# Kernel optimization log

Measured on AMD Instinct MI355X. Metric: run time of the kernel, lower is better.

## Reference

```python
import math
import jax, jax.numpy as jnp
from jax import lax
import numpy as np

D_MODEL = 1024
BATCH = 32
SEQ = 2048
DEPTH = 1
DEC_BATCH = 2
DEC_SEQ = 16384

GRID_W = 64
HEAD_DIM = 128
N_ATTN_HEADS = 4
N_KV_HEADS = 2
N_DN_HEADS = 4
DN_KDIM = 128
DN_VDIM = 128
DN_CONV_K = 5
CHUNK = 64
Q_BLOCK = 128
ROPE_THETA = 10000.0
D_FF = 2752
FFN_CONV_K = 3
EPS = 1e-6

ATTN_Q_W = N_ATTN_HEADS * HEAD_DIM
ATTN_KV_W = N_KV_HEADS * HEAD_DIM
DN_QK_W = N_DN_HEADS * DN_KDIM
DN_V_W = N_DN_HEADS * DN_VDIM
MIX_W = ATTN_Q_W + DN_V_W
IN_W = ATTN_Q_W + 2 * ATTN_KV_W + 2 * DN_QK_W + 2 * DN_V_W + 4 * N_DN_HEADS


def rms_norm(x, w):
    xf = x.astype(jnp.float32)
    y = xf * lax.rsqrt(jnp.mean(xf * xf, axis=-1, keepdims=True) + EPS)
    return (y * w.astype(jnp.float32)).astype(x.dtype)


def l2_norm(x):
    return x * lax.rsqrt(jnp.sum(x * x, axis=-1, keepdims=True) + EPS)


def centred_dwconv(x, w):
    K = w.shape[0]
    T = x.shape[1]
    pad = K // 2
    xp = jnp.pad(x, ((0, 0), (pad, pad), (0, 0)))
    out = xp[:, 0:T] * w[0]
    for j in range(1, K):
        out = out + xp[:, j:j + T] * w[j]
    return out


def _rope_1d(x, pos):
    d = x.shape[-1]
    inv = ROPE_THETA ** (-jnp.arange(0, d, 2, dtype=jnp.float32) / d)
    ang = pos.astype(jnp.float32)[:, None] * inv[None, :]
    cos, sin = jnp.cos(ang), jnp.sin(ang)
    x1, x2 = x[..., : d // 2], x[..., d // 2:]
    return jnp.concatenate([x1 * cos - x2 * sin, x2 * cos + x1 * sin], axis=-1)


def axial_rope(x):
    T = x.shape[2]
    rows_count = T // GRID_W
    rows = jnp.repeat(jnp.arange(rows_count, dtype=jnp.int32), GRID_W)
    cols = jnp.tile(jnp.arange(GRID_W, dtype=jnp.int32), rows_count)
    xf = x.astype(jnp.float32)
    h = x.shape[-1] // 2
    out = jnp.concatenate([_rope_1d(xf[..., :h], rows), _rope_1d(xf[..., h:], cols)], axis=-1)
    return out.astype(x.dtype)


def gqa_attention(q, k, v, q_norm_w, k_norm_w, out_norm_w):
    B, T, _ = q.shape
    G = N_ATTN_HEADS // N_KV_HEADS
    nb = T // Q_BLOCK
    q = rms_norm(q.reshape(B, T, N_ATTN_HEADS, HEAD_DIM), q_norm_w).transpose(0, 2, 1, 3)
    k = rms_norm(k.reshape(B, T, N_KV_HEADS, HEAD_DIM), k_norm_w).transpose(0, 2, 1, 3)
    v = v.reshape(B, T, N_KV_HEADS, HEAD_DIM).transpose(0, 2, 1, 3)
    q = axial_rope(q)
    k = axial_rope(k)
    qb = q.reshape(B, N_KV_HEADS, G, nb, Q_BLOCK, HEAD_DIM).transpose(3, 0, 1, 2, 4, 5)
    scale = HEAD_DIM ** -0.5

    def block(qblk):
        s = jnp.einsum('bkgqd,bksd->bkgqs', qblk, k, preferred_element_type=jnp.float32) * scale
        p = jax.nn.softmax(s, axis=-1)
        return jnp.einsum('bkgqs,bksd->bkgqd', p.astype(v.dtype), v)

    o = lax.map(block, qb)
    o = o.transpose(1, 0, 4, 2, 3, 5).reshape(B, T, N_ATTN_HEADS, HEAD_DIM)
    o = rms_norm(o, out_norm_w)
    return o.reshape(B, T, ATTN_Q_W)


def gated_delta_chunked(q, k, v, g, beta):
    B, H, T, dk = q.shape
    dv = v.shape[-1]
    N = T // CHUNK
    q = q.reshape(B, H, N, CHUNK, dk)
    k = k.reshape(B, H, N, CHUNK, dk)
    v = v.reshape(B, H, N, CHUNK, dv)
    beta = beta.reshape(B, H, N, CHUNK)
    g = jnp.cumsum(g.reshape(B, H, N, CHUNK), axis=-1)
    tril = jnp.tril(jnp.ones((CHUNK, CHUNK), dtype=bool))
    tril_strict = jnp.tril(jnp.ones((CHUNK, CHUNK), dtype=bool), -1)
    diff = g[..., :, None] - g[..., None, :]
    decay = jnp.where(tril, jnp.exp(jnp.minimum(diff, 0.0)), 0.0)
    kb = k * beta[..., None]
    vb = v * beta[..., None]
    L = jnp.where(tril_strict, jnp.einsum('bhncd,bhnsd->bhncs', kb, k) * decay, 0.0)
    a = jnp.eye(CHUNK, dtype=jnp.float32) + L
    rhs = jnp.concatenate([vb, kb * jnp.exp(g)[..., None]], axis=-1)
    sol = lax.linalg.triangular_solve(a, rhs, left_side=True, lower=True, unit_diagonal=True)
    u = sol[..., :dv]
    w = sol[..., dv:]
    attn = jnp.einsum('bhncd,bhnsd->bhncs', q, k) * decay
    qg = q * jnp.exp(g)[..., None]
    kdec = k * jnp.exp(g[..., -1:] - g)[..., None]
    glast = jnp.exp(g[..., -1])

    def step(S, xs):
        u_c, w_c, attn_c, qg_c, kdec_c, gl_c = xs
        v_new = u_c - jnp.einsum('bhcd,bhde->bhce', w_c, S)
        o_c = jnp.einsum('bhcd,bhde->bhce', qg_c, S) + jnp.einsum('bhcs,bhse->bhce', attn_c, v_new)
        S = S * gl_c[..., None, None] + jnp.einsum('bhcd,bhce->bhde', kdec_c, v_new)
        return S, o_c

    xs = (jnp.moveaxis(u, 2, 0), jnp.moveaxis(w, 2, 0), jnp.moveaxis(attn, 2, 0),
          jnp.moveaxis(qg, 2, 0), jnp.moveaxis(kdec, 2, 0), jnp.moveaxis(glast, 2, 0))
    S0 = jnp.zeros((B, H, dk, dv), jnp.float32)
    _, o = lax.scan(step, S0, xs)
    return jnp.moveaxis(o, 0, 2).reshape(B, H, T, dv)


def deltanet_mixer(q, k, v, z, a_f, a_b, b_f, b_b, conv_w, A_log_f, A_log_b, dt_bias_f, dt_bias_b, norm_w):
    B, T, _ = q.shape
    H = N_DN_HEADS
    qkv = jax.nn.silu(centred_dwconv(jnp.concatenate([q, k, v], axis=-1), conv_w))
    qkv = qkv.astype(jnp.float32)
    qh = qkv[..., :DN_QK_W].reshape(B, T, H, DN_KDIM).transpose(0, 2, 1, 3)
    kh = qkv[..., DN_QK_W:2 * DN_QK_W].reshape(B, T, H, DN_KDIM).transpose(0, 2, 1, 3)
    vh = qkv[..., 2 * DN_QK_W:].reshape(B, T, H, DN_VDIM).transpose(0, 2, 1, 3)
    qh = l2_norm(qh) * (DN_KDIM ** -0.5)
    kh = l2_norm(kh)

    def gates(a, b, A_log, dt_bias):
        a = a.astype(jnp.float32)
        g = -jnp.exp(A_log.astype(jnp.float32)) * jax.nn.softplus(a + dt_bias.astype(jnp.float32))
        beta = jax.nn.sigmoid(b.astype(jnp.float32))
        return g.transpose(0, 2, 1), beta.transpose(0, 2, 1)

    g_f, beta_f = gates(a_f, b_f, A_log_f, dt_bias_f)
    g_b, beta_b = gates(a_b, b_b, A_log_b, dt_bias_b)
    o_f = gated_delta_chunked(qh, kh, vh, g_f, beta_f)
    o_b = jnp.flip(gated_delta_chunked(jnp.flip(qh, 2), jnp.flip(kh, 2), jnp.flip(vh, 2),
                                       jnp.flip(g_b, 2), jnp.flip(beta_b, 2)), 2)
    o = (o_f + o_b).transpose(0, 2, 1, 3)
    o = rms_norm(o, norm_w) * jax.nn.silu(z.reshape(B, T, H, DN_VDIM).astype(jnp.float32))
    return o.reshape(B, T, DN_V_W).astype(q.dtype)


def encoder_layer(x, norm1_w, w_in, dn_conv_w, dn_A_log_f, dn_A_log_b, dn_dt_bias_f, dn_dt_bias_b,
                  dn_norm_w, attn_q_norm_w, attn_k_norm_w, attn_out_norm_w, w_out, norm2_w,
                  w_ffn_in, ffn_conv_w, ffn_conv_b, w_ffn_out):
    h = rms_norm(x, norm1_w)
    proj = h @ w_in
    sizes = [ATTN_Q_W, ATTN_KV_W, ATTN_KV_W, DN_QK_W, DN_QK_W, DN_V_W, DN_V_W,
             N_DN_HEADS, N_DN_HEADS, N_DN_HEADS, N_DN_HEADS]
    offsets = np.cumsum(sizes)[:-1].tolist()
    aq, ak, av, dq, dk, dv, dz, a_f, a_b, b_f, b_b = jnp.split(proj, offsets, axis=-1)
    attn_o = gqa_attention(aq, ak, av, attn_q_norm_w, attn_k_norm_w, attn_out_norm_w)
    dn_o = deltanet_mixer(dq, dk, dv, dz, a_f, a_b, b_f, b_b, dn_conv_w,
                          dn_A_log_f, dn_A_log_b, dn_dt_bias_f, dn_dt_bias_b, dn_norm_w)
    mix = jnp.concatenate([attn_o, dn_o.astype(attn_o.dtype)], axis=-1)
    x = x + mix @ w_out
    h = rms_norm(x, norm2_w)
    u = centred_dwconv(h @ w_ffn_in, ffn_conv_w) + ffn_conv_b
    gate, up = u[..., :D_FF], u[..., D_FF:]
    return x + (jax.nn.silu(gate) * up) @ w_ffn_out


def setup_inputs(seed: int = 0) -> dict:
    key = jax.random.key(seed)
    ks = jax.random.split(key, 24)
    f32 = jnp.float32
    L = DEPTH

    def nrm(k, shape, scale):
        return jax.random.normal(k, shape, f32) * scale

    def inv_softplus_dt(k):
        dt = jnp.exp(jax.random.uniform(k, (L, N_DN_HEADS), f32, math.log(1e-3), math.log(1e-1)))
        return dt + jnp.log(-jnp.expm1(-dt))

    return {
        "x_prompt": nrm(ks[0], (BATCH, SEQ, D_MODEL), 1.0),
        "x_sample": nrm(ks[1], (DEC_BATCH, DEC_SEQ, D_MODEL), 1.0),
        "norm1_w": 1.0 + nrm(ks[2], (L, D_MODEL), 0.02),
        "w_in": nrm(ks[3], (L, D_MODEL, IN_W), D_MODEL ** -0.5),
        "dn_conv_w": nrm(ks[4], (L, DN_CONV_K, 2 * DN_QK_W + DN_V_W), DN_CONV_K ** -0.5),
        "dn_A_log_f": jnp.log(jax.random.uniform(ks[5], (L, N_DN_HEADS), f32, 1.0, 16.0)),
        "dn_A_log_b": jnp.log(jax.random.uniform(ks[6], (L, N_DN_HEADS), f32, 1.0, 16.0)),
        "dn_dt_bias_f": inv_softplus_dt(ks[7]),
        "dn_dt_bias_b": inv_softplus_dt(ks[8]),
        "dn_norm_w": 1.0 + nrm(ks[9], (L, DN_VDIM), 0.02),
        "attn_q_norm_w": 1.0 + nrm(ks[10], (L, HEAD_DIM), 0.02),
        "attn_k_norm_w": 1.0 + nrm(ks[11], (L, HEAD_DIM), 0.02),
        "attn_out_norm_w": 1.0 + nrm(ks[12], (L, HEAD_DIM), 0.02),
        "w_out": nrm(ks[13], (L, MIX_W, D_MODEL), MIX_W ** -0.5),
        "norm2_w": 1.0 + nrm(ks[14], (L, D_MODEL), 0.02),
        "w_ffn_in": nrm(ks[15], (L, D_MODEL, 2 * D_FF), D_MODEL ** -0.5),
        "ffn_conv_w": nrm(ks[16], (L, FFN_CONV_K, 2 * D_FF), FFN_CONV_K ** -0.5),
        "ffn_conv_b": nrm(ks[17], (L, 2 * D_FF), 0.02),
        "w_ffn_out": nrm(ks[18], (L, D_FF, D_MODEL), D_FF ** -0.5),
    }


def reference(x_prompt, x_sample, norm1_w, w_in, dn_conv_w, dn_A_log_f, dn_A_log_b, dn_dt_bias_f,
              dn_dt_bias_b, dn_norm_w, attn_q_norm_w, attn_k_norm_w, attn_out_norm_w, w_out, norm2_w,
              w_ffn_in, ffn_conv_w, ffn_conv_b, w_ffn_out):
    def trunk(x):
        for l in range(DEPTH):
            x = encoder_layer(x, norm1_w[l], w_in[l], dn_conv_w[l], dn_A_log_f[l], dn_A_log_b[l],
                              dn_dt_bias_f[l], dn_dt_bias_b[l], dn_norm_w[l], attn_q_norm_w[l],
                              attn_k_norm_w[l], attn_out_norm_w[l], w_out[l], norm2_w[l],
                              w_ffn_in[l], ffn_conv_w[l], ffn_conv_b[l], w_ffn_out[l])
        return x

    y_prompt = trunk(x_prompt)
    y_sample = trunk(x_sample)
    return (y_prompt, y_sample)
```

## Files before the change

### kernel.hip

```cpp
#include <hip/hip_runtime.h>
#include <hip/hip_cooperative_groups.h>
#include <cstdio>
#include <cstdint>
#include <utility>
namespace cg = cooperative_groups;

typedef unsigned short bf16_t;
typedef short bf16x8 __attribute__((ext_vector_type(8)));
typedef short s16x4 __attribute__((ext_vector_type(4)));
typedef float f32x16 __attribute__((ext_vector_type(16)));
typedef float f32x4 __attribute__((ext_vector_type(4)));
typedef float f32x2 __attribute__((ext_vector_type(2)));
typedef unsigned u32x4 __attribute__((ext_vector_type(4)));
typedef unsigned u32x2 __attribute__((ext_vector_type(2)));
typedef __bf16 bfv2 __attribute__((ext_vector_type(2)));
#define DI __device__ __forceinline__
#define MFMA32(a, b, c) __builtin_amdgcn_mfma_f32_32x32x16_bf16((a), (b), (c), 0, 0, 0)

constexpr int M_TOK = 98304, MP = 65536, DM = 1024;
constexpr int INW = 3088, INWP = 3328, DFF = 2752, DFF2 = 5504, DFF2P = 5632;
constexpr int NTHR = 512;
constexpr size_t U1 = (size_t)M_TOK * 512 * 2;
constexpr int LDS_BYTES = 163840;
constexpr int NCHUNK = M_TOK / 64;
// ... 31 lines not shown
};

DI float bf2f(bf16_t v) { return __uint_as_float(((unsigned)v) << 16); }
DI unsigned cvtpk(float lo, float hi) { f32x2 v = {lo, hi}; bfv2 r = __builtin_convertvector(v, bfv2); return __builtin_bit_cast(unsigned, r); }
DI bf16_t f2bf(float x) { return (bf16_t)(cvtpk(x, 0.f) & 0xffffu); }
DI float bflo(unsigned w) { return __uint_as_float(w << 16); }
DI float bfhi(unsigned w) { return __uint_as_float(w & 0xffff0000u); }
DI int crow(int r, int hi) { return (r & 3) + 8 * (r >> 2) + 4 * hi; }
DI float silu_f(float v) { return v * __builtin_amdgcn_rcpf(1.f + __expf(-v)); }
DI const float* xrow(const Params& p, int m) { return m < MP ? p.x_prompt + (size_t)m * DM : p.x_sample + (size_t)(m - MP) * DM; }
DI void seq_of(int m, int& base, int& t, int& T) { if (m < MP) { base = m & ~2047; t = m & 2047; T = 2048; } else { int r = m - MP; base = MP + (r & ~16383); t = r & 16383; T = 16384; } }
DI bf16x8 pack8(const f32x16& x, int s) {
    u32x4 w = {cvtpk(x[8 * s], x[8 * s + 1]), cvtpk(x[8 * s + 2], x[8 * s + 3]), cvtpk(x[8 * s + 4], x[8 * s + 5]), cvtpk(x[8 * s + 6], x[8 * s + 7])};
    return __builtin_bit_cast(bf16x8, w);
}
DI bf16x8 ld2x64(const char* p0, const char* p1) { u32x2 a = *(const u32x2*)p0, b = *(const u32x2*)p1; u32x4 w = {a.x, a.y, b.x, b.y}; return __builtin_bit_cast(bf16x8, w); }

DI void transpose_w(const float* in, int K, int N, bf16_t* out, int Kpad, int tile, char* lds, const float* kscale = nullptr) {
    float* tl = (float*)lds;
    const int nkt = Kpad / 64, tid = threadIdx.x;
    const int k0 = (tile % nkt) * 64, n0 = (tile / nkt) * 64;
    __syncthreads();
#pragma unroll
    for (int i = 0; i < 8; ++i) { int nl = tid & 63, kl = (tid >> 6) + 8 * i; int n = n0 + nl; float v = (n < N && k0 + kl < K) ? in[(size_t)(k0 + kl) * N + n] : 0.f; if (kscale) v *= kscale[k0 + kl]; tl[kl * 65 + nl] = v; }
    __syncthreads();
#pragma unroll
    for (int i = 0; i < 8; ++i) { int kl = tid & 63, nl = (tid >> 6) + 8 * i; out[(size_t)(n0 + nl) * Kpad + k0 + kl] = f2bf(tl[kl * 65 + nl]); }
}

DI void rmsnorm_rows(const Params& p, bool from_out, const float* w, bf16_t* dst) {
    const int wid = threadIdx.x >> 6, lane = threadIdx.x & 63;
    const int gw = blockIdx.x * 8 + wid, nw = gridDim.x * 8;
    f32x4 wv[4];
#pragma unroll
    for (int i = 0; i < 4; ++i) wv[i] = *(const f32x4*)(w + i * 256 + lane * 4);
    for (int m0 = gw; m0 < M_TOK; m0 += 2 * nw) {
        f32x4 v[2][4];
#pragma unroll
        for (int q = 0; q < 2; ++q) {
            const int m = min(m0 + q * nw, M_TOK - 1);
            const float* src = from_out ? (const float*)(p.out + (size_t)m * DM) : xrow(p, m);
#pragma unroll
            for (int i = 0; i < 4; ++i) v[q][i] = *(const f32x4*)(src + i * 256 + lane * 4);
        }
#pragma unroll
        for (int q = 0; q < 2; ++q) {
            const int m = m0 + q * nw;
            float ss = 0.f;
#pragma unroll
            for (int i = 0; i < 4; ++i) ss += v[q][i][0] * v[q][i][0] + v[q][i][1] * v[q][i][1] + v[q][i][2] * v[q][i][2] + v[q][i][3] * v[q][i][3];
#pragma unroll
            for (int o = 32; o >= 1; o >>= 1) ss += __shfl_xor(ss, o);
            const float rs = rsqrtf(ss * (1.f / 1024.f) + 1e-6f);
            if (m < M_TOK) {
#pragma unroll
                for (int i = 0; i < 4; ++i) {
                    u32x2 o2 = {cvtpk(v[q][i][0] * rs * wv[i][0], v[q][i][1] * rs * wv[i][1]), cvtpk(v[q][i][2] * rs * wv[i][2], v[q][i][3] * rs * wv[i][3])};
                    *(u32x2*)(dst + (size_t)m * DM + i * 256 + lane * 4) = o2;
                }
            }
        }
    }
}

__device__ const double kInvFreq[32] = {1.0, 0.7498942093324559, 0.5623413251903491, 0.4216965034285822, 0.31622776601683794, 0.23713737056616552, 0.1778279410038923, 0.1333521432163324, 0.1, 0.07498942093324558, 0.05623413251903491, 0.042169650342858224, 0.03162277660168379, 0.023713737056616554, 0.01778279410038923, 0.01333521432163324, 0.01, 0.007498942093324558, 0.005623413251903491, 0.004216965034285823, 0.0031622776601683794, 0.0023713737056616554, 0.0017782794100389228, 0.001333521432163324, 0.001, 0.0007498942093324559, 0.0005623413251903491, 0.00042169650342858224, 0.00031622776601683794, 0.00023713737056616554, 0.00017782794100389227, 0.0001333521432163324};

DI void phase0(const Params& p, char* lds) {
    char* ws = p.ws;
    const int nt0 = 16 * (INWP / 64), nt1 = 16 * 16, nt2 = 16 * (DFF2P / 64), nt3 = (DFFP / 64) * 16;
    for (int t = blockIdx.x; t < nt0 + nt1 + nt2 + nt3; t += gridDim.x) {
        if (t < nt0) transpose_w(p.w_in, 1024, INW, (bf16_t*)(ws + OFF_WIN), 1024, t, lds);
        else if (t < nt0 + nt1) transpose_w(p.w_out, 1024, 1024, (bf16_t*)(ws + OFF_WOUT), 1024, t - nt0, lds);
        else if (t < nt0 + nt1 + nt2) transpose_w(p.w_ffn_in, 1024, DFF2, (bf16_t*)(ws + OFF_WFFI), 1024, t - nt0 - nt1, lds, p.norm2_w);
        else transpose_w(p.w_ffn_out, DFF, 1024, (bf16_t*)(ws + OFF_WFFO), DFFP, t - nt0 - nt1 - nt2, lds);
    }
    if (blockIdx.x == 0 && threadIdx.x < 32) {
        const double w = kInvFreq[threadIdx.x], w2 = w * w;
        double sn = 0.0, cs = 0.0, ts = w, tc = 1.0;
        for (int k = 0; k < 12; ++k) { sn += ts; cs += tc; tc = -tc * w2 / ((2 * k + 1) * (2 * k + 2)); ts = -ts * w2 / ((2 * k + 2) * (2 * k + 3)); }
        double c = 1.0, s = 0.0; float* tab = (float*)(ws + OFF_ROPE);
        for (int pos = 0; pos < 256; ++pos) { tab[(pos * 32 + threadIdx.x) * 2] = (float)c; tab[(pos * 32 + threadIdx.x) * 2 + 1] = (float)s; double c2 = c * cs - s * sn, s2 = s * cs + c * sn; c = c2; s = s2; }
    }
    if (blockIdx.x == 0 && threadIdx.x == 64) { atomicExch((unsigned*)(ws + OFF_CTR), 0u); }
    for (int i = blockIdx.x * NTHR + threadIdx.x; i < M_TOK; i += gridDim.x * NTHR) ((float*)(ws + OFF_SS))[i] = 0.f;
    rmsnorm_rows(p, false, p.norm1_w, (bf16_t*)p.out);
}

namespace pg8 {
#define PG8_LAS __attribute__((address_space(3)))
constexpr int BM = 256, BK = 64, HALF = 128, HTB = HALF * BK * 2, STAGE_BYTES = 8 * HTB;
DI int lds_byte(int r, int c) { const int st = (r >> 4) * 2 + (c >> 5), rr = r & 15, cc = c & 31, ob = rr * 64 + cc * 2; return st * 1024 + (ob ^ (((ob >> 9) & 1) << 5)); }
DI void stage_rc(int b, int& R, int& C) { const int st = b / 1024, sb = b % 1024, swz = sb ^ (((sb >> 9) & 1) << 5); R = (st >> 1) * 16 + swz / 64; C = (st & 1) * 32 + (swz % 64) / 2; }
DI int perm32(int rho) { const int n = rho >> 4, i = rho & 15; return 8 * (i >> 2) + 4 * n + (i & 3); }
struct Unit { int pm, pn; };
struct Gemm { const bf16_t* A; const bf16_t* Bt; int M, N, K; };
struct XcdOrder {
    int nN, mpx, bpx, xcd, loc, total;
    DI void init(int mt_cnt, int nN_) { nN = nN_; mpx = mt_cnt / 8; bpx = gridDim.x / 8; xcd = blockIdx.x % 8; loc = blockIdx.x / 8; total = mpx * nN; }
    DI bool next(int i, Unit& u) const {
        const int j = loc + i * bpx; if (j >= total) return false;
        const int grp = j / (4 * nN), rem = j % (4 * nN);
        u.pm = xcd * mpx + grp * 4 + (rem & 3); u.pn = rem >> 2; return true;
    }
    DI void a_ready(const Unit&) const {}
    DI void done(const Unit&) const {}
};
template <class Epi, class Sched, bool ALIGN_EPI = false, bool SP2 = false>
__device__ __forceinline__ void gemm_phase(PG8_LAS unsigned char* lds, const Gemm g, const Sched& S, const Epi& E) {
    const int tid = threadIdx.x, wid = __builtin_amdgcn_readfirstlane(tid >> 6), lane = tid & 63, wr = wid >> 2, wc = wid & 3, fr = lane & 15, fq = lane >> 4;
    const int K = g.K, nt = K / BK;
    unsigned voffA[2], voffB[2];
#pragma unroll
    for (int i = 0; i < 2; ++i) { int R, C; stage_rc(tid * 16 + i * 8192, R, C); const int Rb = Epi::PERM ? ((R & ~31) + perm32(R & 31)) : R;
        voffA[i] = (unsigned)(R * K + C) * 2u; voffB[i] = (unsigned)(Rb * K + C) * 2u; }
    const size_t kstep = (size_t)(BK * 2);
    const size_t hstep = (size_t)HALF * K * 2;
    const size_t tstep = 2 * hstep;
    const unsigned ldsw = (unsigned)wid * 1024u;
    const int aoff = lds_byte(wr * 64 + fr, fq * 8), boff = lds_byte(wc * 32 + fr, fq * 8);
#define PG8_SA(b, h) (((b) * 2 + (h)) * HTB)
#define PG8_SB(b, h) ((4 + (b) * 2 + (h)) * HTB)
#define PG8_STAGE(bufoff, gbase, voff) do { _Pragma("unroll") for (int _i = 0; _i < 2; ++_i) \
        __builtin_amdgcn_global_load_lds((const unsigned*)((const char*)(gbase) + (voff)[_i]), (PG8_LAS unsigned*)(lds + (bufoff) + ldsw + _i * 8192), 16, 0, 0); } while (0)
#define PG8_LDA(dst, b, h) do { _Pragma("unroll") for (int m = 0; m < 4; ++m) _Pragma("unroll") for (int k = 0; k < 2; ++k) dst[m][k] = *(const PG8_LAS bf16x8*)(lds + PG8_SA(b, h) + aoff + m * 2048 + k * 1024); } while (0)
#define PG8_LDB(dst, b, h) do { _Pragma("unroll") for (int n = 0; n < 2; ++n) _Pragma("unroll") for (int k = 0; k < 2; ++k) dst[n][k] = *(const PG8_LAS bf16x8*)(lds + PG8_SB(b, h) + boff + n * 2048 + k * 1024); } while (0)
#define PG8_MMA(ai, bj, At, Bt) do { __builtin_amdgcn_s_setprio(1); _Pragma("unroll") for (int m = 0; m < 4; ++m) _Pragma("unroll") for (int n = 0; n < 2; ++n) _Pragma("unroll") for (int k = 0; k < 2; ++k) \
        acc[ai][bj][m][n] = __builtin_amdgcn_mfma_f32_16x16x32_bf16(Bt[n][k], At[m][k], acc[ai][bj][m][n], 0, 0, 0); __builtin_amdgcn_s_setprio(0); } while (0)
#define PG8_WAIT_V(n) asm volatile("s_waitcnt vmcnt(" #n ")" ::: "memory")
#define PG8_WAIT_L(n) asm volatile("s_waitcnt lgkmcnt(" #n ")" ::: "memory")
#define PG8_BAR __builtin_amdgcn_s_barrier()
#define PG8_SCHED __builtin_amdgcn_sched_barrier(0)
    Unit cur, nxt; int ui = 0;
    if (!S.next(0, cur)) return;
    f32x4 acc[2][2][4][2];
#pragma unroll
    for (int a = 0; a < 2; ++a)
#pragma unroll
        for (int b = 0; b < 2; ++b)
#pragma unroll
            for (int m = 0; m < 4; ++m)
#pragma unroll
                for (int n = 0; n < 2; ++n) acc[a][b][m][n] = (f32x4){0.f, 0.f, 0.f, 0.f};
    bf16x8 At[4][2], B0[2][2], B1[2][2];
    const char* cA = (const char*)g.A + (size_t)cur.pm * tstep; const char* cB = (const char*)g.Bt + (size_t)cur.pn * tstep;
    S.a_ready(cur);
    if constexpr (SP2) {
        PG8_STAGE(PG8_SB(0, 0), cB, voffB); PG8_STAGE(PG8_SB(0, 1), cB + hstep, voffB); PG8_STAGE(PG8_SA(0, 0), cA, voffA); PG8_STAGE(PG8_SA(0, 1), cA + hstep, voffA);
        if (wr == 1) PG8_BAR;
        PG8_WAIT_V(2); PG8_BAR;
        PG8_STAGE(PG8_SB(1, 0), cB + kstep, voffB); PG8_STAGE(PG8_SA(1, 0), cA + kstep, voffA); PG8_STAGE(PG8_SB(1, 1), cB + hstep + kstep, voffB);
        PG8_WAIT_V(6); PG8_BAR;
    } else {
        PG8_STAGE(PG8_SB(0, 0), cB, voffB); PG8_STAGE(PG8_SA(0, 0), cA, voffA); PG8_STAGE(PG8_SB(0, 1), cB + hstep, voffB); PG8_STAGE(PG8_SA(0, 1), cA + hstep, voffA);
        if (wr == 1) PG8_BAR;
        PG8_WAIT_V(4); PG8_BAR;
        PG8_STAGE(PG8_SB(1, 0), cB + kstep, voffB); PG8_STAGE(PG8_SA(1, 0), cA + kstep, voffA); PG8_STAGE(PG8_SB(1, 1), cB + hstep + kstep, voffB);
        PG8_WAIT_V(6); PG8_BAR;
    }
    for (;;) {
        const bool has_next = S.next(ui + 1, nxt);
        const char* nA = has_next ? (const char*)g.A + (size_t)nxt.pm * tstep : cA; const char* nB = has_next ? (const char*)g.Bt + (size_t)nxt.pn * tstep : cB;
        for (int t = 0; t < nt; t += 2) {
            const bool last = (t == nt - 2);
            const char* a1 = cA + (size_t)(t + 1) * kstep;
            const char* a2 = last ? nA : cA + (size_t)(t + 2) * kstep; const char* b2 = last ? nB : cB + (size_t)(t + 2) * kstep;
            const char* a3 = a2 + kstep; const char* b3 = b2 + kstep;
// ... 470 lines not shown
#pragma unroll
        for (int i = 0; i < 16; ++i) S[d][i] = 0.f;
    const int slab = wid & 3;
    struct URegs { u32x4 un[2][2]; float gl; };
    auto uload = [&](int n, URegs& U) {
        int lane = lane0; asm volatile("" : "+v"(lane));
        const int cn = dir ? N - 1 - n : n; const size_t ci = (size_t)((gch0 + cn) * 4 + h) * 2 + dir;
        const bf16_t* Uc = UcB + ci * 8192;
#pragma unroll
        for (int pt = 0; pt < 2; ++pt) { const u32x4* sp = (const u32x4*)(Uc + ((slab * 2 + pt) * 64 + lane) * 16); U.un[pt][0] = sp[0]; U.un[pt][1] = sp[1]; }
        U.gl = GcB[ci * 64 + 63];
    };
    auto compute = [&](int n, int par, URegs& U) {
        int lane = lane0; asm volatile("" : "+v"(lane));
        const int r32 = lane & 31, hh = lane >> 5;
        const char* buf = lds + par * SL_BUF;
        f32x16 vn[2], o[2];
#pragma unroll
        for (int pt = 0; pt < 2; ++pt) {
            const unsigned uu[8] = {U.un[pt][0].x, U.un[pt][0].y, U.un[pt][0].z, U.un[pt][0].w, U.un[pt][1].x, U.un[pt][1].y, U.un[pt][1].z, U.un[pt][1].w};
#pragma unroll
            for (int e = 0; e < 8; ++e) { vn[pt][2 * e] = bflo(uu[e]); vn[pt][2 * e + 1] = bfhi(uu[e]); }
#pragma unroll
            for (int i = 0; i < 16; ++i) o[pt][i] = 0.f;
        }
        const float gl = __expf(U.gl);
        if (n + 2 < N) uload(n + 2, U);
#pragma unroll
        for (int ks = 0; ks < 8; ++ks) {
            const bf16x8 sb = pack8(S[ks >> 1], ks & 1);
            const int off = (ks * 16 + 4 * hh) * 2;
#pragma unroll
            for (int pt = 0; pt < 2; ++pt) {
                const char* wr = buf + SL_W + (pt * 32 + r32) * 264 + off;
                const char* qr = buf + SL_QG + (pt * 32 + r32) * 264 + off;
                vn[pt] = MFMA32(ld2x64(wr, wr + 16), sb, vn[pt]);
                o[pt] = MFMA32(ld2x64(qr, qr + 16), sb, o[pt]);
            }
        }
        bf16x8 vb[4];
#pragma unroll
        for (int kp = 0; kp < 4; ++kp) vb[kp] = pack8(vn[kp >> 1], kp & 1);
#pragma unroll
        for (int d = 0; d < 4; ++d) S[d] = S[d] * gl;
#pragma unroll
        for (int kp = 0; kp < 4; ++kp) {
            const int off = (kp * 16 + 4 * hh) * 2;
#pragma unroll
            for (int pt = 0; pt < 2; ++pt) { const char* ar = buf + SL_AT + (pt * 32 + r32) * 136 + off; o[pt] = MFMA32(ld2x64(ar, ar + 16), vb[kp], o[pt]); }
#pragma unroll
            for (int d = 0; d < 4; ++d) { const char* kr = buf + SL_KDT + (d * 32 + r32) * 136 + off; S[d] = MFMA32(ld2x64(kr, kr + 16), vb[kp], S[d]); }
        }
        const int cn = dir ? N - 1 - n : n; const size_t mrow0 = (size_t)(gch0 + cn) * 64;
#pragma unroll
        for (int pt = 0; pt < 2; ++pt)
#pragma unroll
            for (int i = 0; i < 16; ++i) {
                const int pi = pt * 32 + crow(i, hh), tl = dir ? 63 - pi : pi;
                Oout[(mrow0 + tl) * 512 + h * 128 + slab * 32 + r32] = f2bf(o[pt][i]);
            }
    };
    __syncthreads();
    if (loader) {
        LRegs RA, RB;
        issue(0, RA); issue(1, RB); commit(0, RA); issue(2, RA);
        __syncthreads();
        for (int n = 0; n < N; n += 2) {
            commit(1, RB); if (n + 3 < N) issue(n + 3, RB);
            __syncthreads();
            if (n + 2 < N) { commit(0, RA); if (n + 4 < N) issue(n + 4, RA); }
            __syncthreads();
        }
    } else {
        URegs UA, UB;
        uload(0, UA); uload(1, UB);
        __syncthreads();
        for (int n = 0; n < N; n += 2) {
            compute(n, 0, UA);
            __syncthreads();
            compute(n + 1, 1, UB);
            __syncthreads();
        }
    }
}

constexpr int LDA_ = 1024, LDO_ = 1024;
constexpr size_t SHM_V = 64 * 128 * 2, SHM_K = 64 * 128 * 2;
#define KSWZ(row, colB) ((row) * 256 + ((colB) ^ (((row) & 7) << 4)))
#define SBAR() __builtin_amdgcn_sched_barrier(0)

DI unsigned cvtpk_a(float lo, float hi) { unsigned r; asm volatile("v_cvt_pk_bf16_f32 %0, %1, %2" : "=v"(r) : "v"(lo), "v"(hi)); return r; }
DI float smA_max0(const f32x16& p0) {
    float mx = p0[0];
#pragma unroll
    for (int r = 1; r < 16; ++r) mx = fmaxf(mx, p0[r]);
    return mx;
}
DI float smA_max1(float mx, const f32x16& p1) {
#pragma unroll
    for (int r = 0; r < 16; ++r) mx = fmaxf(mx, p1[r]);
    auto rr = __builtin_amdgcn_permlane32_swap(__float_as_uint(mx), __float_as_uint(mx), false, false);
    return fmaxf(__uint_as_float(rr[0]), __uint_as_float(rr[1]));
}
template <int LO> DI void smA_exp(f32x16& p0) {
#pragma unroll
    for (int r = LO; r < LO + 8; ++r) p0[r] = __builtin_amdgcn_exp2f(p0[r]);
}
template <bool FIRST> DI void smB(f32x16& p0, f32x16& p1, float pmax, float& m_reg, float& alpha) {
    if (!FIRST && __builtin_expect(__all(pmax <= ATHR2), 1)) { alpha = 1.f; }
    else {
        const float delta = FIRST ? pmax : fmaxf(pmax, 0.f);
        alpha = __builtin_amdgcn_exp2f(-delta); m_reg += delta;
#pragma unroll
        for (int r = 0; r < 16; ++r) { p0[r] *= alpha; p1[r] -= delta; }
    }
}
template <bool FIRST> DI void partialSM(f32x16& p0, f32x16& p1, float& m_reg, float& alpha) {
    const float pmax = smA_max1(smA_max0(p0), p1);
    smA_exp<0>(p0); smA_exp<8>(p0);
    smB<FIRST>(p0, p1, pmax, m_reg, alpha);
}
DI void finishSM(f32x16& p0, f32x16& p1, float alpha, float& l_reg, bf16x8& pa0, bf16x8& pa1, bf16x8& pa2, bf16x8& pa3) {
#pragma unroll
    for (int r = 0; r < 16; ++r) p1[r] = __builtin_amdgcn_exp2f(p1[r]);
    float ps = 0;
#pragma unroll
    for (int r = 0; r < 16; ++r) ps += p0[r];
#pragma unroll
    for (int r = 0; r < 16; ++r) ps += p1[r];
    { auto rr = __builtin_amdgcn_permlane32_swap(__float_as_uint(ps), __float_as_uint(ps), false, false);
      ps = __uint_as_float(rr[0]) + __uint_as_float(rr[1]); }
    l_reg = l_reg * alpha + ps;
#define PK4(P, BASE, OUT) do { unsigned a0 = cvtpk_a(P[BASE + 0], P[BASE + 1]), a1 = cvtpk_a(P[BASE + 2], P[BASE + 3]);   \
    unsigned b0 = cvtpk_a(P[BASE + 4], P[BASE + 5]), b1 = cvtpk_a(P[BASE + 6], P[BASE + 7]);                              \
    auto r0 = __builtin_amdgcn_permlane32_swap(a0, b0, false, false); auto r1 = __builtin_amdgcn_permlane32_swap(a1, b1, false, false); \
    u32x4 w = {r0[0], r1[0], r0[1], r1[1]}; OUT = __builtin_bit_cast(bf16x8, w); } while (0)
    PK4(p0, 0, pa0); PK4(p0, 8, pa1); PK4(p1, 0, pa2); PK4(p1, 8, pa3);
#undef PK4
}
DI void qkt(f32x16& p0, f32x16& p1, const char* Ks, const bf16x8* qr, float negm, int r32, int hi) {
#pragma unroll
    for (int i = 0; i < 16; ++i) { p0[i] = negm; p1[i] = negm; }
#pragma unroll
    for (int d0 = 0; d0 < 8; ++d0) { const int cb = (d0 * 16 + hi * 8) * 2;
        bf16x8 b0 = *(const bf16x8*)(Ks + KSWZ(r32, cb));
        bf16x8 b1 = *(const bf16x8*)(Ks + KSWZ(32 + r32, cb));
        p0 = MFMA32(b0, qr[d0], p0);
        p1 = MFMA32(b1, qr[d0], p1); }
}
DI int v_st(int k, int c) { const int kk = (k & ~0xC) | ((k & 4) << 1) | ((k & 8) >> 1); return ((kk >> 3) * 4 + (c >> 5)) * 512 + ((kk & 7) * 32 + (c & 31)) * 2; }
DI int v_rd_base(int lane) { return ((lane & 3) << 3) | (((lane >> 2) & 3) << 6) | (((lane >> 4) & 1) << 5) | (((lane >> 5) & 1) << 8); }
constexpr int v_rd_off(int d0, int ks, int half) { return d0 * 512 + ks * 4096 + half * 2048; }
template <int OFF> DI s16x4 tr_read(int vb) { s16x4 r; asm volatile("ds_read_b64_tr_b16 %0, %1 offset:%2" : "=&v"(r) : "v"(vb), "i"(OFF) : "memory"); return r; }
template <int D0> DI void pv_one(f32x16& od, int vb, bf16x8 pa0, bf16x8 pa1, bf16x8 pa2, bf16x8 pa3) {
    const s16x4 l0 = tr_read<v_rd_off(D0, 0, 0)>(vb), h0 = tr_read<v_rd_off(D0, 0, 1)>(vb), l1 = tr_read<v_rd_off(D0, 1, 0)>(vb), h1 = tr_read<v_rd_off(D0, 1, 1)>(vb);
    const s16x4 l2 = tr_read<v_rd_off(D0, 2, 0)>(vb), h2 = tr_read<v_rd_off(D0, 2, 1)>(vb), l3 = tr_read<v_rd_off(D0, 3, 0)>(vb), h3 = tr_read<v_rd_off(D0, 3, 1)>(vb);
    asm volatile("s_waitcnt lgkmcnt(0)" ::: "memory"); SBAR();
#define PK(L, H) (bf16x8){L[0], L[1], L[2], L[3], H[0], H[1], H[2], H[3]}
    od = MFMA32(pa0, PK(l0, h0), od);
    od = MFMA32(pa1, PK(l1, h1), od);
    od = MFMA32(pa2, PK(l2, h2), od);
    od = MFMA32(pa3, PK(l3, h3), od);
#undef PK
}
DI float pv_d0_sm(f32x16* o, int vb, bf16x8 pa0, bf16x8 pa1, bf16x8 pa2, bf16x8 pa3, f32x16& q0, f32x16& q1) {
    pv_one<0>(o[0], vb, pa0, pa1, pa2, pa3); const float mx0 = smA_max0(q0);
// ... 1 lines not shown
    pv_one<2>(o[2], vb, pa0, pa1, pa2, pa3); smA_exp<0>(q0);
    pv_one<3>(o[3], vb, pa0, pa1, pa2, pa3); smA_exp<8>(q0);
    return pmax;
}
DI void pv_d0(f32x16* o, int vb, bf16x8 pa0, bf16x8 pa1, bf16x8 pa2, bf16x8 pa3) {
    pv_one<0>(o[0], vb, pa0, pa1, pa2, pa3); pv_one<1>(o[1], vb, pa0, pa1, pa2, pa3); pv_one<2>(o[2], vb, pa0, pa1, pa2, pa3); pv_one<3>(o[3], vb, pa0, pa1, pa2, pa3);
}

DI void attn_unit(const bf16_t* __restrict__ Qb, const bf16_t* __restrict__ Kh, const bf16_t* __restrict__ Vh, bf16_t* __restrict__ Ob, const float* __restrict__ onw, int seq, char* lds) {
    int tid_ = threadIdx.x; asm volatile("" : "+v"(tid_));
    const int tid = tid_, wid = tid >> 6, lane = tid & 63, r32 = lane & 31, hi = lane >> 5;
    char* V_lds = lds; char* K_lds = lds + 2 * SHM_V;
    float* wsf = (float*)(lds + 2 * SHM_V + 2 * SHM_K) + wid * 64; float* li_l = wsf; float* al_l = wsf + 32;
    float m_reg = 0.f, l_reg = 0; f32x16 o[4]; bf16x8 qr[8];
#pragma unroll
    for (int d = 0; d < 4; ++d)
#pragma unroll
        for (int i = 0; i < 16; ++i) o[d][i] = 0.f;
    const bf16_t* Qw = Qb + (long)((wid & 3) * 32 + r32) * LDA_ + (wid >> 2) * 128 + hi * 8;
#pragma unroll
    for (int d0 = 0; d0 < 8; ++d0) qr[d0] = *(const bf16x8*)(Qw + d0 * 16);
    const int sr = tid >> 4, sc = (tid & 15) * 8, vst0 = v_st(sr, sc), vst1 = v_st(32 + sr, sc);
    const int vb0 = (int)(uintptr_t)V_lds + v_rd_base(lane);
    struct { bf16x8 vs0, vs1, ks0, ks1; } sr_[1];
#define SLOAD(i, k0) do { sr_[i].vs0 = *(const bf16x8*)(&Vh[(long)((k0) + sr) * LDA_ + sc]); sr_[i].vs1 = *(const bf16x8*)(&Vh[(long)((k0) + 32 + sr) * LDA_ + sc]); \
    sr_[i].ks0 = *(const bf16x8*)(&Kh[(long)((k0) + sr) * LDA_ + sc]); sr_[i].ks1 = *(const bf16x8*)(&Kh[(long)((k0) + 32 + sr) * LDA_ + sc]); } while (0)
#define SWRITE(b, i) do { *(bf16x8*)(V_lds + (b) * SHM_V + vst0) = sr_[i].vs0;          \
    *(bf16x8*)(V_lds + (b) * SHM_V + vst1) = sr_[i].vs1; int kc = sc * 2;               \
    *(bf16x8*)(K_lds + (b) * SHM_K + KSWZ(sr, kc)) = sr_[i].ks0;                       \
    *(bf16x8*)(K_lds + (b) * SHM_K + KSWZ(32 + sr, kc)) = sr_[i].ks1; } while (0)
#define SWAIT() asm volatile("s_waitcnt vmcnt(0)" ::: "memory")
#define RESC(a) do { if (__any((a) < 1.f)) { if (hi == 0) al_l[r32] = (a); asm volatile("s_waitcnt lgkmcnt(0)" ::: "memory"); \
    _Pragma("unroll") for (int d = 0; d < 4; ++d) _Pragma("unroll") for (int r = 0; r < 16; ++r) o[d][r] *= al_l[crow(r, hi)]; } } while (0)
    f32x16 pA0, pA1, pB0, pB1; float alA, alB; bf16x8 pa0, pa1, pa2, pa3; const int NT = seq / 64;
    constexpr int SE = 0, SO = 0;
    SLOAD(SE, 0); asm volatile("s_waitcnt vmcnt(0)" ::: "memory"); SWRITE(0, SE); __syncthreads();
    qkt(pA0, pA1, K_lds, qr, 0.f, r32, hi); partialSM<true>(pA0, pA1, m_reg, alA);
    SLOAD(SO, 64);
    SWAIT(); SWRITE(1, SO); __syncthreads();
    for (int j = 1; j + 1 < NT; j += 2) {
        SBAR(); qkt(pB0, pB1, K_lds + SHM_K, qr, -m_reg, r32, hi);
        finishSM(pA0, pA1, alA, l_reg, pa0, pa1, pa2, pa3); SBAR();
        SLOAD(SO, (j + 1) * 64); SBAR();
        { const float pm = pv_d0_sm(o, vb0, pa0, pa1, pa2, pa3, pB0, pB1); smB<false>(pB0, pB1, pm, m_reg, alB); }
        __syncthreads(); SWAIT(); SWRITE(0, SE);
        RESC(alB); __syncthreads();
        SBAR(); qkt(pA0, pA1, K_lds, qr, -m_reg, r32, hi);
        finishSM(pB0, pB1, alB, l_reg, pa0, pa1, pa2, pa3); SBAR();
        SLOAD(SE, (j + 2) * 64); SBAR();
        { const float pm = pv_d0_sm(o, vb0 + (int)SHM_V, pa0, pa1, pa2, pa3, pA0, pA1); smB<false>(pA0, pA1, pm, m_reg, alA); }
        __syncthreads(); SWAIT(); SWRITE(1, SO);
        RESC(alA); __syncthreads();
    }
    SBAR(); qkt(pB0, pB1, K_lds + SHM_K, qr, -m_reg, r32, hi);
    finishSM(pA0, pA1, alA, l_reg, pa0, pa1, pa2, pa3); SBAR();
    { const float pm = pv_d0_sm(o, vb0, pa0, pa1, pa2, pa3, pB0, pB1); smB<false>(pB0, pB1, pm, m_reg, alB); }
    __syncthreads(); RESC(alB);
    finishSM(pB0, pB1, alB, l_reg, pa0, pa1, pa2, pa3); SBAR();
    pv_d0(o, vb0 + (int)SHM_V, pa0, pa1, pa2, pa3);
    if (hi == 0) li_l[r32] = l_reg; asm volatile("s_waitcnt lgkmcnt(0)" ::: "memory");
    float wn[4];
#pragma unroll
    for (int d0 = 0; d0 < 4; ++d0) wn[d0] = onw[d0 * 32 + r32];
    bf16_t* Ow = Ob + (long)((wid & 3) * 32) * LDO_ + (wid >> 2) * 128;
#pragma unroll
    for (int r = 0; r < 16; ++r) {
        const int orow = crow(r, hi);
        const float rl = __builtin_amdgcn_rcpf(li_l[orow]);
        float v[4]; float ss = 0.f;
#pragma unroll
        for (int d0 = 0; d0 < 4; ++d0) { v[d0] = o[d0][r] * rl; ss += v[d0] * v[d0]; }
#pragma unroll
        for (int of = 16; of >= 1; of >>= 1) ss += __shfl_xor(ss, of);
        const float rs = rsqrtf(ss * (1.f / 128.f) + 1e-6f);
#pragma unroll
        for (int d0 = 0; d0 < 4; ++d0) Ow[(long)orow * LDO_ + d0 * 32 + r32] = f2bf(v[d0] * rs * wn[d0]);
    }
#undef SLOAD
#undef SWRITE
#undef SWAIT
#undef RESC
}

DI void phase_dn_combine(const Params& p) {
    char* ws = p.ws;
    const bf16_t* of = (const bf16_t*)(ws + OFF_OF); const bf16_t* ob = (const bf16_t*)(ws + OFF_OB); const bf16_t* z = (const bf16_t*)(ws + OFF_Z);
    bf16_t* mix = (bf16_t*)(ws + OFF_MIX);
    const int j = threadIdx.x & 15;
    const int gid = (blockIdx.x * NTHR + threadIdx.x) >> 4, ng = (gridDim.x * NTHR) >> 4;
    float nw[8];
#pragma unroll
    for (int e = 0; e < 8; ++e) nw[e] = p.dn_norm_w[j * 8 + e];
    for (int u0 = gid; u0 < M_TOK * 4; u0 += 2 * ng) {
        u32x4 a[2], b[2], zz[2]; bool ok[2];
#pragma unroll
        for (int q = 0; q < 2; ++q) {
            const int u = u0 + q * ng; ok[q] = u < M_TOK * 4;
            if (ok[q]) { const size_t off = (size_t)u * 128 + j * 8; a[q] = *(const u32x4*)(of + off); b[q] = *(const u32x4*)(ob + off); zz[q] = *(const u32x4*)(z + off); }
            else { a[q] = (u32x4){0u, 0u, 0u, 0u}; b[q] = a[q]; zz[q] = a[q]; }
        }
#pragma unroll
        for (int q = 0; q < 2; ++q) {
            const int u = u0 + q * ng;
            const unsigned aa[4] = {a[q].x, a[q].y, a[q].z, a[q].w}, bb[4] = {b[q].x, b[q].y, b[q].z, b[q].w}, zq[4] = {zz[q].x, zz[q].y, zz[q].z, zz[q].w};
            float v[8], zf[8]; float ss = 0.f;
#pragma unroll
            for (int e = 0; e < 4; ++e) { v[2 * e] = bflo(aa[e]) + bflo(bb[e]); v[2 * e + 1] = bfhi(aa[e]) + bfhi(bb[e]); zf[2 * e] = bflo(zq[e]); zf[2 * e + 1] = bfhi(zq[e]); }
#pragma unroll
            for (int e = 0; e < 8; ++e) ss += v[e] * v[e];
#pragma unroll
            for (int o = 8; o >= 1; o >>= 1) ss += __shfl_xor(ss, o);
            const float rs = rsqrtf(ss * (1.f / 128.f) + 1e-6f);
            float r[8];
#pragma unroll
            for (int e = 0; e < 8; ++e) r[e] = v[e] * rs * nw[e] * silu_f(zf[e]);
            if (ok[q]) *(u32x4*)(mix + (size_t)(u >> 2) * 1024 + 512 + (u & 3) * 128 + j * 8) = (u32x4){cvtpk(r[0], r[1]), cvtpk(r[2], r[3]), cvtpk(r[4], r[5]), cvtpk(r[6], r[7])};
        }
    }
}

DI void phase_ffn_act(const Params& p, int slab) {
    char* ws = p.ws;
    const bf16_t* us = (const bf16_t*)(ws + OFF_US); bf16_t* act = (bf16_t*)(ws + OFF_ACT);
    constexpr int NG = DFFP / 8;
    const int nthreads = gridDim.x * NTHR, tpg = nthreads / NG;
    const int gt = blockIdx.x * NTHR + threadIdx.x, cg8 = gt % NG, sidx = gt / NG;
    if (sidx >= tpg) return;
    const int seglen = (MSLAB + tpg - 1) / tpg;
    const int t_beg = sidx * seglen, t_end = min(MSLAB, t_beg + seglen);
    const int c8 = cg8 * 8, m0 = slab * MSLAB;
    if (c8 >= DFF) { for (int ml = t_beg; ml < t_end; ++ml) *(u32x4*)(act + (size_t)ml * DFFP + c8) = (u32x4){0u, 0u, 0u, 0u}; return; }
    float wg[3][8], wu[3][8], bg[8], bu[8];
#pragma unroll
    for (int e = 0; e < 8; ++e) { bg[e] = p.ffn_conv_b[c8 + e]; bu[e] = p.ffn_conv_b[DFF + c8 + e]; }
#pragma unroll
    for (int j = 0; j < 3; ++j)
#pragma unroll
        for (int e = 0; e < 8; ++e) { wg[j][e] = p.ffn_conv_w[(size_t)j * DFF2 + c8 + e]; wu[j][e] = p.ffn_conv_w[(size_t)j * DFF2 + DFF + c8 + e]; }
    auto ldrow = [&](int ml, u32x4& g, u32x4& u) {
        if (ml >= 0 && ml < MSLAB) { const bf16_t* row = us + (size_t)ml * DFF2; g = *(const u32x4*)(row + c8); u = *(const u32x4*)(row + DFF + c8); }
        else { g = (u32x4){0u, 0u, 0u, 0u}; u = g; }
    };
    u32x4 gp, up, gc, uc, gn, un, gn2, un2, gn3, un3, gn4, un4;
    ldrow(t_beg - 1, gp, up); ldrow(t_beg, gc, uc); ldrow(t_beg + 1, gn, un); ldrow(t_beg + 2, gn2, un2); ldrow(t_beg + 3, gn3, un3);
    for (int ml = t_beg; ml < t_end; ++ml) {
        ldrow(ml + 4, gn4, un4);
        int base, t, T; seq_of(m0 + ml, base, t, T);
        const float mp = t > 0 ? 1.f : 0.f, mn = t + 1 < T ? 1.f : 0.f;
        const unsigned gpa[4] = {gp.x, gp.y, gp.z, gp.w}, gca[4] = {gc.x, gc.y, gc.z, gc.w}, gna[4] = {gn.x, gn.y, gn.z, gn.w};
        const unsigned upa[4] = {up.x, up.y, up.z, up.w}, uca[4] = {uc.x, uc.y, uc.z, uc.w}, una[4] = {un.x, un.y, un.z, un.w};
        float r[8];
#pragma unroll
        for (int e = 0; e < 4; ++e) {
            const float g0 = bg[2 * e] + mp * bflo(gpa[e]) * wg[0][2 * e] + bflo(gca[e]) * wg[1][2 * e] + mn * bflo(gna[e]) * wg[2][2 * e];
            const float g1 = bg[2 * e + 1] + mp * bfhi(gpa[e]) * wg[0][2 * e + 1] + bfhi(gca[e]) * wg[1][2 * e + 1] + mn * bfhi(gna[e]) * wg[2][2 * e + 1];
            const float u0 = bu[2 * e] + mp * bflo(upa[e]) * wu[0][2 * e] + bflo(uca[e]) * wu[1][2 * e] + mn * bflo(una[e]) * wu[2][2 * e];
            const float u1 = bu[2 * e + 1] + mp * bfhi(upa[e]) * wu[0][2 * e + 1] + bfhi(uca[e]) * wu[1][2 * e + 1] + mn * bfhi(una[e]) * wu[2][2 * e + 1];
            r[2 * e] = silu_f(g0) * u0; r[2 * e + 1] = silu_f(g1) * u1;
        }
        *(u32x4*)(act + (size_t)ml * DFFP + c8) = (u32x4){cvtpk(r[0], r[1]), cvtpk(r[2], r[3]), cvtpk(r[4], r[5]), cvtpk(r[6], r[7])};
        gp = gc; up = uc; gc = gn; uc = un; gn = gn2; un = un2; gn2 = gn3; un2 = un3; gn3 = gn4; un3 = un4;
    }
}

constexpr int NPHASE = 14;
constexpr int Q_DNS = 16, Q_ATS = 512, Q_DNP = 256, Q_ATP = 1024, Q_TOTAL = Q_DNS + Q_ATS + Q_DNP + Q_ATP;

DI void run_phase(const Params& p, int ph, char* lds) {
    char* ws = p.ws;
    switch (ph) {
    case 0: phase0(p, lds); break;
    case 1: {
        FInProj f{(bf16_t*)((char*)p.out + 2 * U1), (bf16_t*)(ws + OFF_PROJD), (bf16_t*)(ws + OFF_Z), (float*)(ws + OFF_GATES)};
        run_gemm(lds, (const bf16_t*)p.out, (const bf16_t*)(ws + OFF_WIN), 1024, M_TOK / 256, INWP / 256, f);
    } break;
    case 2: {
        phase_attn_prep(p);
        {
            u32x2 xr[20];
#pragma unroll
            for (int r = 0; r < 20; ++r) xr[r] = (u32x2){0u, 0u};
            if ((int)blockIdx.x < NCHUNK * 4) dn_prep_load(p, blockIdx.x >> 2, blockIdx.x & 3, xr);
            for (int u = blockIdx.x; u < NCHUNK * 4; u += gridDim.x) {
                const int un = u + gridDim.x;
                dn_prep_unit(p, u >> 2, u & 3, lds, xr, un < NCHUNK * 4 ? (un >> 2) : -1, un & 3);
            }
        }
    } break;
    case 3: {
        unsigned* ctr = (unsigned*)(ws + OFF_CTR);
        int* item_s = (int*)(lds + LDS_BYTES - 16);
        const bf16_t* bufA = (const bf16_t*)((char*)p.out + 2 * U1);
        bf16_t* ao = (bf16_t*)(ws + OFF_MIX);
        for (;;) {
            __syncthreads();
            if (threadIdx.x == 0) *item_s = (int)atomicAdd(ctr, 1u);
            __syncthreads();
            const int it = __builtin_amdgcn_readfirstlane(*item_s);
            if (it >= Q_TOTAL) break;
#ifndef SKIP_SCAN
            if (it < Q_DNS) { const int sq = it >> 3; dn_scan_item(p, MP + sq * 16384, 16384, (it >> 1) & 3, it & 1, lds); }
#else
            if (it < Q_DNS) {}
#endif
            else if (it >= Q_DNS + Q_ATS && it < Q_DNS + Q_ATS + Q_DNP) {
#ifndef SKIP_SCAN
                const int u = it - Q_DNS - Q_ATS; dn_scan_item(p, (u >> 3) * 2048, 2048, (u >> 1) & 3, u & 1, lds);
#endif
            } else {
                size_t r0; int kvh, qb, seq;
                if (it < Q_DNS + Q_ATS) { const int u = it - Q_DNS, bk = u >> 7; qb = u & 127; kvh = bk & 1; r0 = (size_t)MP + (size_t)(bk >> 1) * 16384; seq = 16384; }
                else { const int u = it - Q_DNS - Q_ATS - Q_DNP, bk = u >> 4; qb = u & 15; kvh = bk & 1; r0 = (size_t)(bk >> 1) * 2048; seq = 2048; }
#ifndef SKIP_ATTN
                attn_unit(bufA + (r0 + qb * 128) * 1024 + kvh * 256, bufA + r0 * 1024 + 512 + kvh * 128, bufA + r0 * 1024 + 768 + kvh * 128,
                          ao + (r0 + qb * 128) * 1024 + kvh * 256, p.o_norm_w, seq, lds);
#endif
            }
        }
    } break;
    case 4: phase_dn_combine(p); break;
    case 5: {
        pg8::Gemm g{(const bf16_t*)(ws + OFF_MIX), (const bf16_t*)(ws + OFF_WOUT), M_TOK, 1024, 1024};
        pg8::XcdOrder S; S.init(M_TOK / 256, 4);
        EpiOutProj E{p.x_prompt, p.x_sample, p.out, (bf16_t*)(ws + OFF_H2), (float*)(ws + OFF_SS)};
        pg8::gemm_phase<EpiOutProj, pg8::XcdOrder, true, true>((PG8_LAS unsigned char*)lds, g, S, E);
    } break;
    case 6: break;
    case 7: case 10: {
        const int slab = ph == 7 ? 0 : 1;
        FU f{(bf16_t*)(ws + OFF_US), (const float*)(ws + OFF_SS) + (size_t)slab * MSLAB};
        run_gemm(lds, (const bf16_t*)(ws + OFF_H2) + (size_t)slab * MSLAB * 1024, (const bf16_t*)(ws + OFF_WFFI), 1024, MSLAB / 256, DFF2P / 256, f);
    } break;
    case 8: case 11: phase_ffn_act(p, ph == 8 ? 0 : 1); break;
    case 9: case 12: {
        const int slab = ph == 9 ? 0 : 1;
        FResOut f{p.out + (size_t)slab * MSLAB * DM};
        run_gemm(lds, (const bf16_t*)(ws + OFF_ACT), (const bf16_t*)(ws + OFF_WFFO), DFFP, MSLAB / 256, 4, f);
    } break;
    default: break;
    }
}

DI void grid_bar(unsigned* ctr, unsigned target) {
    asm volatile("s_waitcnt vmcnt(0)" ::: "memory");
    __syncthreads();
    if (threadIdx.x == 0) {
        __builtin_amdgcn_fence(__ATOMIC_RELEASE, "agent");
        asm volatile("s_waitcnt vmcnt(0)" ::: "memory");
        __hip_atomic_fetch_add(ctr, 1u, __ATOMIC_RELAXED, __HIP_MEMORY_SCOPE_AGENT);
        while (__hip_atomic_load(ctr, __ATOMIC_RELAXED, __HIP_MEMORY_SCOPE_AGENT) < target) __builtin_amdgcn_s_sleep(4);
        __builtin_amdgcn_fence(__ATOMIC_ACQUIRE, "agent");
        asm volatile("s_waitcnt vmcnt(0)" ::: "memory");
    }
    __syncthreads();
}

__global__ void __launch_bounds__(NTHR) mega(Params p, int ph0, int ph1) {
    extern __shared__ __attribute__((aligned(16))) char lds[];
    cg::grid_group grid = cg::this_grid();
#ifdef ONLY_PH
    run_phase(p, ONLY_PH, lds);
#else
    unsigned* bar = (unsigned*)(p.ws + OFF_CTR + 1024);
    run_phase(p, 0, lds); grid.sync();
    run_phase(p, 1, lds); grid_bar(bar, 1u * gridDim.x);
    run_phase(p, 2, lds); grid_bar(bar, 2u * gridDim.x);
    run_phase(p, 3, lds); grid_bar(bar, 3u * gridDim.x);
    run_phase(p, 4, lds); grid_bar(bar, 4u * gridDim.x);
    run_phase(p, 5, lds); grid_bar(bar, 5u * gridDim.x);
    run_phase(p, 7, lds); grid_bar(bar, 6u * gridDim.x);
    run_phase(p, 8, lds); grid_bar(bar, 7u * gridDim.x);
    run_phase(p, 9, lds);
    run_phase(p, 10, lds); grid_bar(bar, 8u * gridDim.x);
    run_phase(p, 11, lds); grid_bar(bar, 9u * gridDim.x);
    run_phase(p, 12, lds);
#endif
}

extern "C" void kernel_launch(void* const* d_in, const int* in_sizes, int n_in, void* d_out, int out_size, void* d_ws, size_t ws_size, hipStream_t stream) {
    static int grid_blocks = 0;
    if (!grid_blocks) {
        hipFuncSetAttribute((const void*)mega, hipFuncAttributeMaxDynamicSharedMemorySize, LDS_BYTES);
        int dev = 0, cus = 0, per_cu = 0;
        hipGetDevice(&dev);
        hipDeviceGetAttribute(&cus, hipDeviceAttributeMultiprocessorCount, dev);
        hipOccupancyMaxActiveBlocksPerMultiprocessor(&per_cu, mega, NTHR, LDS_BYTES);
        if (per_cu < 1) per_cu = 1;
        grid_blocks = cus;
        if (grid_blocks % 8) grid_blocks -= grid_blocks % 8;
    }
    Params p{};
    p.x_prompt = (const float*)d_in[0]; p.x_sample = (const float*)d_in[1]; p.norm1_w = (const float*)d_in[2]; p.w_in = (const float*)d_in[3];
    p.dn_conv_w = (const float*)d_in[4]; p.A_log_f = (const float*)d_in[5]; p.A_log_b = (const float*)d_in[6]; p.dt_f = (const float*)d_in[7];
    p.dt_b = (const float*)d_in[8]; p.dn_norm_w = (const float*)d_in[9]; p.q_norm_w = (const float*)d_in[10]; p.k_norm_w = (const float*)d_in[11];
    p.o_norm_w = (const float*)d_in[12]; p.w_out = (const float*)d_in[13]; p.norm2_w = (const float*)d_in[14]; p.w_ffn_in = (const float*)d_in[15];
    p.ffn_conv_w = (const float*)d_in[16]; p.ffn_conv_b = (const float*)d_in[17]; p.w_ffn_out = (const float*)d_in[18];
    p.out = (float*)d_out; p.ws = (char*)d_ws;
    hipMemsetAsync((char*)d_ws + OFF_CTR, 0, 4096, stream);
    int ph0 = 0, ph1 = NPHASE - 1;
    void* args[] = {&p, &ph0, &ph1};
    hipError_t e = hipLaunchCooperativeKernel((void*)mega, dim3(grid_blocks), dim3(NTHR), args, LDS_BYTES, stream);
    if (e != hipSuccess) fprintf(stderr, "cooperative launch failed: %s (grid %d)\n", hipGetErrorString(e), grid_blocks);
}
```

Measured before the change: 5.675 ms.

## Fuse DeltaNet combine into attention/scan phase via per-sequence counters

Removes the separate DeltaNet combine phase and its grid barrier. Each scan item now increments a per-sequence completion counter, and new work items appended to the phase-3 queue spin on that counter (8 scans per sequence) before running the combine for their 256-token range. The combine can then overlap with the remaining attention work instead of waiting at a global barrier. The cost is a spin-wait dependency inside the dynamic queue, which could stall blocks if combine items are dequeued before the scans they depend on finish.

```diff
diff --git a/kernel.hip b/kernel.hip
--- a/kernel.hip
+++ b/kernel.hip
@@ -137,6 +137,7 @@
         for (int pos = 0; pos < 256; ++pos) { tab[(pos * 32 + threadIdx.x) * 2] = (float)c; tab[(pos * 32 + threadIdx.x) * 2 + 1] = (float)s; double c2 = c * cs - s * sn, s2 = s * cs + c * sn; c = c2; s = s2; }
     }
     if (blockIdx.x == 0 && threadIdx.x == 64) { atomicExch((unsigned*)(ws + OFF_CTR), 0u); }
+    if (blockIdx.x == 0 && threadIdx.x >= 128 && threadIdx.x < 128 + 34) atomicExch((unsigned*)(ws + OFF_CTR + 2048) + (threadIdx.x - 128), 0u);
     for (int i = blockIdx.x * NTHR + threadIdx.x; i < M_TOK; i += gridDim.x * NTHR) ((float*)(ws + OFF_SS))[i] = 0.f;
     rmsnorm_rows(p, false, p.norm1_w, (bf16_t*)p.out);
 }
@@ -773,6 +774,14 @@
             __syncthreads();
         }
     }
+    asm volatile("s_waitcnt vmcnt(0)" ::: "memory");
+    __syncthreads();
+    if (tid == 0) {
+        __builtin_amdgcn_fence(__ATOMIC_RELEASE, "agent");
+        asm volatile("s_waitcnt vmcnt(0)" ::: "memory");
+        const int sidx = seqbase < MP ? (seqbase >> 11) : 32 + ((seqbase - MP) >> 14);
+        __hip_atomic_fetch_add((unsigned*)(ws + OFF_CTR + 2048) + sidx, 1u, __ATOMIC_RELAXED, __HIP_MEMORY_SCOPE_AGENT);
+    }
 }
 
 constexpr int LDA_ = 1024, LDO_ = 1024;
@@ -940,20 +949,19 @@
 #undef RESC
 }
 
-DI void phase_dn_combine(const Params& p) {
+DI void dn_combine_range(const Params& p, int u_begin, int u_end, int gid, int ng) {
     char* ws = p.ws;
     const bf16_t* of = (const bf16_t*)(ws + OFF_OF); const bf16_t* ob = (const bf16_t*)(ws + OFF_OB); const bf16_t* z = (const bf16_t*)(ws + OFF_Z);
     bf16_t* mix = (bf16_t*)(ws + OFF_MIX);
     const int j = threadIdx.x & 15;
-    const int gid = (blockIdx.x * NTHR + threadIdx.x) >> 4, ng = (gridDim.x * NTHR) >> 4;
     float nw[8];
 #pragma unroll
     for (int e = 0; e < 8; ++e) nw[e] = p.dn_norm_w[j * 8 + e];
-    for (int u0 = gid; u0 < M_TOK * 4; u0 += 2 * ng) {
+    for (int u0 = u_begin + gid; u0 < u_end; u0 += 2 * ng) {
         u32x4 a[2], b[2], zz[2]; bool ok[2];
 #pragma unroll
         for (int q = 0; q < 2; ++q) {
-            const int u = u0 + q * ng; ok[q] = u < M_TOK * 4;
+            const int u = u0 + q * ng; ok[q] = u < u_end;
             if (ok[q]) { const size_t off = (size_t)u * 128 + j * 8; a[q] = *(const u32x4*)(of + off); b[q] = *(const u32x4*)(ob + off); zz[q] = *(const u32x4*)(z + off); }
             else { a[q] = (u32x4){0u, 0u, 0u, 0u}; b[q] = a[q]; zz[q] = a[q]; }
         }
@@ -1022,7 +1030,7 @@
 }
 
 constexpr int NPHASE = 14;
-constexpr int Q_DNS = 16, Q_ATS = 512, Q_DNP = 256, Q_ATP = 1024, Q_TOTAL = Q_DNS + Q_ATS + Q_DNP + Q_ATP;
+constexpr int Q_DNS = 16, Q_ATS = 512, Q_DNP = 256, Q_ATP = 1024, Q_CMB = M_TOK / 256, Q_TOTAL = Q_DNS + Q_ATS + Q_DNP + Q_ATP + Q_CMB;
 
 DI void run_phase(const Params& p, int ph, char* lds) {
     char* ws = p.ws;
@@ -1061,6 +1069,18 @@
 #else
             if (it < Q_DNS) {}
 #endif
+            else if (it >= Q_DNS + Q_ATS + Q_DNP + Q_ATP) {
+                const int c = it - (Q_DNS + Q_ATS + Q_DNP + Q_ATP), tok0 = c * 256;
+                const int sidx = tok0 < MP ? (tok0 >> 11) : 32 + ((tok0 - MP) >> 14);
+                if (threadIdx.x == 0) {
+                    unsigned* dp = (unsigned*)(ws + OFF_CTR + 2048) + sidx;
+                    while (__hip_atomic_load(dp, __ATOMIC_RELAXED, __HIP_MEMORY_SCOPE_AGENT) < 8u) __builtin_amdgcn_s_sleep(8);
+                    __builtin_amdgcn_fence(__ATOMIC_ACQUIRE, "agent");
+                    asm volatile("s_waitcnt vmcnt(0)" ::: "memory");
+                }
+                __syncthreads();
+                dn_combine_range(p, tok0 * 4, tok0 * 4 + 1024, threadIdx.x >> 4, NTHR >> 4);
+            }
             else if (it >= Q_DNS + Q_ATS && it < Q_DNS + Q_ATS + Q_DNP) {
 #ifndef SKIP_SCAN
                 const int u = it - Q_DNS - Q_ATS; dn_scan_item(p, (u >> 3) * 2048, 2048, (u >> 1) & 3, u & 1, lds);
@@ -1076,7 +1096,7 @@
             }
         }
     } break;
-    case 4: phase_dn_combine(p); break;
+    case 4: break;
     case 5: {
         pg8::Gemm g{(const bf16_t*)(ws + OFF_MIX), (const bf16_t*)(ws + OFF_WOUT), M_TOK, 1024, 1024};
         pg8::XcdOrder S; S.init(M_TOK / 256, 4);
@@ -1124,13 +1144,12 @@
     run_phase(p, 1, lds); grid_bar(bar, 1u * gridDim.x);
     run_phase(p, 2, lds); grid_bar(bar, 2u * gridDim.x);
     run_phase(p, 3, lds); grid_bar(bar, 3u * gridDim.x);
-    run_phase(p, 4, lds); grid_bar(bar, 4u * gridDim.x);
-    run_phase(p, 5, lds); grid_bar(bar, 5u * gridDim.x);
-    run_phase(p, 7, lds); grid_bar(bar, 6u * gridDim.x);
-    run_phase(p, 8, lds); grid_bar(bar, 7u * gridDim.x);
+    run_phase(p, 5, lds); grid_bar(bar, 4u * gridDim.x);
+    run_phase(p, 7, lds); grid_bar(bar, 5u * gridDim.x);
+    run_phase(p, 8, lds); grid_bar(bar, 6u * gridDim.x);
     run_phase(p, 9, lds);
-    run_phase(p, 10, lds); grid_bar(bar, 8u * gridDim.x);
-    run_phase(p, 11, lds); grid_bar(bar, 9u * gridDim.x);
+    run_phase(p, 10, lds); grid_bar(bar, 7u * gridDim.x);
+    run_phase(p, 11, lds); grid_bar(bar, 8u * gridDim.x);
     run_phase(p, 12, lds);
 #endif
 }
```

After: 5.669 ms. No clear change (-0.1%).
